# Kernel optimization log

Measured on AMD Instinct MI355X. Metric: run time of the kernel, lower is better.

## Reference

```python
import math
import jax
import jax.numpy as jnp
from jax import lax

D_MODEL = 1024
BATCH = 8
SEQ = 4096
DEPTH = 4

MEM_LEN = 256
MAX_POS_OFFSET = 4096

DN_HEADS = 4
DN_HEAD_DIM = 128
DN_KEY_DIM = DN_HEADS * DN_HEAD_DIM
DN_QKV_DIM = 3 * DN_KEY_DIM
DN_CONV = 4
DN_CHUNK = 64

SW_HEADS = 8
SW_HEAD_DIM = 64
SW_DIM = SW_HEADS * SW_HEAD_DIM
SW_BRANCHES = ((128, 1), (512, 4), (2048, 16))
SW_BLOCK = 128
ROPE_THETA = 10000.0

IN_SPLITS = (DN_QKV_DIM, DN_KEY_DIM, DN_HEADS, DN_HEADS, SW_DIM, SW_DIM, SW_DIM)
HYB_IN = sum(IN_SPLITS)
HYB_MIX = DN_KEY_DIM + SW_DIM

S5_GROUP = 16
S5_GROUPS = D_MODEL // S5_GROUP
S5_STATE = 64

X_HEADS = 4
X_HEAD_DIM = D_MODEL // X_HEADS

FFN_HIDDEN = -(-8 * D_MODEL // (3 * 256)) * 256

N_EVEN = (DEPTH + 1) // 2
N_ODD = DEPTH // 2
DEEPNORM_ALPHA = (2 * DEPTH) ** 0.25
DEEPNORM_BETA = (8 * DEPTH) ** -0.25
LN_EPS = 1e-5
RMS_EPS = 1e-6


def _split_points(sizes):
    pts, acc = [], 0
    for s in sizes[:-1]:
        acc += s
        pts.append(acc)
    return pts


def layer_norm(x, g, b):
    xf = x.astype(jnp.float32)
    mu = xf.mean(-1, keepdims=True)
    var = jnp.square(xf - mu).mean(-1, keepdims=True)
    return (xf - mu) * lax.rsqrt(var + LN_EPS) * g.astype(jnp.float32) + b.astype(jnp.float32)


def post_norm(h, sub, g, b):
    return layer_norm(DEEPNORM_ALPHA * h.astype(jnp.float32) + sub.astype(jnp.float32), g, b).astype(h.dtype)


def rms_norm(x, g):
    xf = x.astype(jnp.float32)
    return xf * lax.rsqrt(jnp.mean(xf * xf, -1, keepdims=True) + RMS_EPS) * g.astype(jnp.float32)


def l2_normalize(x):
    xf = x.astype(jnp.float32)
    return xf * lax.rsqrt(jnp.sum(xf * xf, -1, keepdims=True) + RMS_EPS)


def causal_depthwise_conv(x, w):
    k, c = w.shape
    return lax.conv_general_dilated(
        x, w.astype(x.dtype)[:, None, :], window_strides=(1,), padding=[(k - 1, 0)],
        dimension_numbers=('NWC', 'WIO', 'NWC'), feature_group_count=c)


def rope(x, pos):
    d = x.shape[-1]
    inv_freq = ROPE_THETA ** (-jnp.arange(0, d, 2, dtype=jnp.float32) / d)
    ang = pos.astype(jnp.float32)[..., None] * inv_freq
    cos, sin = jnp.cos(ang)[:, :, None, :], jnp.sin(ang)[:, :, None, :]
    xf = x.astype(jnp.float32)
    x1, x2 = xf[..., : d // 2], xf[..., d // 2:]
    return jnp.concatenate([x1 * cos - x2 * sin, x2 * cos + x1 * sin], -1).astype(x.dtype)


def gated_delta_rule(q, k, v, g, beta):
    bsz, s, h, dk = q.shape
    dv = v.shape[-1]
    c = DN_CHUNK
    n = s // c

    def chunk(t):
        return t.reshape(bsz, n, c, h, -1).transpose(0, 3, 1, 2, 4)

    q = chunk(q) * (dk ** -0.5)
    k = chunk(k)
    v = chunk(v)
    g = jnp.cumsum(chunk(g[..., None])[..., 0], axis=-1)
    beta = chunk(beta[..., None])[..., 0]
    causal = jnp.tril(jnp.ones((c, c), dtype=bool))
    strict = jnp.tril(jnp.ones((c, c), dtype=bool), -1)
    decay = jnp.exp(jnp.where(causal, g[..., :, None] - g[..., None, :], -jnp.inf))
    k_beta = k * beta[..., None]
    lower = jnp.where(strict, jnp.einsum('bhnid,bhnjd->bhnij', k_beta, k), 0.0) * decay
    eye = jnp.eye(c, dtype=jnp.float32)
    rhs = jnp.concatenate([v * beta[..., None], k_beta * jnp.exp(g)[..., None]], axis=-1)
    sol = lax.linalg.triangular_solve(lower + eye, rhs, left_side=True, lower=True,
                                      unit_diagonal=True)
    u, w = sol[..., :dv], sol[..., dv:]
    intra = jnp.einsum('bhnid,bhnjd->bhnij', q, k) * decay
    q_dec = q * jnp.exp(g)[..., None]
    g_last = g[..., -1]
    k_dec = k * jnp.exp(g_last[..., None] - g)[..., None]

    def step(state, inp):
        q_c, w_c, u_c, k_c, a_c, gl = inp
        v_new = u_c - jnp.einsum('bhcd,bhde->bhce', w_c, state)
        out = (jnp.einsum('bhcd,bhde->bhce', q_c, state)
               + jnp.einsum('bhij,bhje->bhie', a_c, v_new))
        state = state * jnp.exp(gl)[..., None, None] + jnp.einsum('bhcd,bhce->bhde', k_c, v_new)
        return state, out

    xs = tuple(jnp.moveaxis(t, 2, 0) for t in (q_dec, w, u, k_dec, intra, g_last))
    state0 = jnp.zeros((bsz, h, dk, dv), jnp.float32)
    _, out = lax.scan(step, state0, xs)
    return out.transpose(1, 0, 3, 2, 4).reshape(bsz, s, h, dv)


def gated_deltanet(qkv, z, b_logit, a_logit, conv_w, a_log, dt_bias, norm_g):
    bsz, s, _ = qkv.shape
    qkv = jax.nn.silu(causal_depthwise_conv(qkv, conv_w))
    q, k, v = jnp.split(qkv, [DN_KEY_DIM, 2 * DN_KEY_DIM], axis=-1)
    heads = lambda t: t.reshape(bsz, s, DN_HEADS, DN_HEAD_DIM)
    q = l2_normalize(heads(q))
    k = l2_normalize(heads(k))
    v = heads(v).astype(jnp.float32)
    beta = jax.nn.sigmoid(b_logit.astype(jnp.float32))
    g = -jnp.exp(a_log.astype(jnp.float32)) * jax.nn.softplus(
        a_logit.astype(jnp.float32) + dt_bias.astype(jnp.float32))
    o = gated_delta_rule(q, k, v, g, beta)
    o = rms_norm(o, norm_g) * jax.nn.silu(heads(z).astype(jnp.float32))
    return o.reshape(bsz, s, DN_KEY_DIM)


def dilated_branch(q, k, v, window, dilation):
    bsz, s, h, d = q.shape
    steps = window // dilation
    span = dilation * SW_BLOCK
    s_pad = -(-s // span) * span
    length = s_pad // dilation
    nb = length // SW_BLOCK

    def to_blocks(t):
        t = jnp.pad(t, ((0, 0), (0, s_pad - s), (0, 0), (0, 0)))
        t = t.reshape(bsz, length, dilation, h, -1).transpose(0, 2, 1, 3, 4)
        return t.reshape(bsz, dilation, nb, SW_BLOCK, h, -1)

    def with_prev(t):
        prev = jnp.pad(t, ((0, 0), (0, 0), (1, 0), (0, 0), (0, 0), (0, 0)))[:, :, :-1]
        return jnp.concatenate([prev, t], axis=3)

    def from_blocks(t):
        t = t.reshape(bsz, dilation, length, h, -1).transpose(0, 2, 1, 3, 4)
        return t.reshape(bsz, s_pad, h, -1)[:, :s]

    qb = to_blocks(q)
    kw = with_prev(to_blocks(k))
    vw = with_prev(to_blocks(v))
    scores = jnp.einsum('brnqhd,brnkhd->brnhqk', qb, kw,
                        preferred_element_type=jnp.float32) * (d ** -0.5)
    qi = jnp.arange(SW_BLOCK)[:, None] + SW_BLOCK
    kj = jnp.arange(2 * SW_BLOCK)[None, :]
    dist = qi - kj
    blk = jnp.arange(nb)[:, None, None]
    valid = (dist >= 0) & (dist <= steps) & (blk * SW_BLOCK + kj - SW_BLOCK >= 0)
    scores = jnp.where(valid[None, None, :, None], scores, -jnp.inf)
    m = scores.max(-1, keepdims=True)
    p = jnp.exp(scores - m)
    l = p.sum(-1)
    o = jnp.einsum('brnhqk,brnkhd->brnqhd', p, vw.astype(jnp.float32))
    o = o / jnp.swapaxes(l, -1, -2)[..., None]
    lse = jnp.swapaxes(m[..., 0] + jnp.log(l), -1, -2)
    return from_blocks(o), from_blocks(lse[..., None])[..., 0]


def dilated_attention(q, k, v, pos):
    q = rope(q, pos)
    k = rope(k, pos)
    outs, lses = [], []
    for window, dilation in SW_BRANCHES:
        o, lse = dilated_branch(q, k, v, window, dilation)
        outs.append(o)
        lses.append(lse)
    wts = jax.nn.softmax(jnp.stack(lses), axis=0)[..., None]
    return jnp.sum(jnp.stack(outs) * wts, axis=0)


def delta_dilated_mixer(h, positions, w_in, conv_w, a_log, dt_bias, norm_g, w_out):
    bsz, s, _ = h.shape
    proj = h @ w_in
    dn_qkv, dn_z, dn_b, dn_a, sw_q, sw_k, sw_v = jnp.split(proj, _split_points(IN_SPLITS), axis=-1)
    a_out = gated_deltanet(dn_qkv, dn_z, dn_b, dn_a, conv_w, a_log, dt_bias, norm_g)
    heads = lambda t: t.reshape(bsz, s, SW_HEADS, SW_HEAD_DIM)
    b_out = dilated_attention(heads(sw_q), heads(sw_k), heads(sw_v), positions).reshape(bsz, s, SW_DIM)
    mixed = jnp.concatenate([a_out, b_out], axis=-1).astype(h.dtype)
    return mixed @ w_out


def _lin_rec_combine(e1, e2):
    a1, b1 = e1
    a2, b2 = e2
    return a1 * a2, a2 * b1 + b2


def s5_mixer(u, a_re, a_im, log_dt, b_re, b_im, c_re, c_im, d_skip, w_o, w_g):
    bsz, s, d = u.shape
    uf = u.astype(jnp.float32)
    ug = uf.reshape(bsz, s, S5_GROUPS, S5_GROUP)
    f32 = jnp.float32
    a = lax.complex(a_re.astype(f32), a_im.astype(f32))
    dt = jnp.exp(log_dt.astype(f32))[:, None]
    a_bar = jnp.exp(a * dt)
    b_bar = ((a_bar - 1.0) / a)[..., None] * lax.complex(b_re.astype(f32), b_im.astype(f32))
    bu = jnp.einsum('gph,bsgh->bsgp', b_bar, ug.astype(jnp.complex64))
    a_seq = jnp.broadcast_to(a_bar, (1, s) + a_bar.shape)
    _, states = lax.associative_scan(_lin_rec_combine, (a_seq, bu), axis=1)
    y = (jnp.einsum('ghp,bsgp->bsgh', c_re.astype(f32), states.real)
         - jnp.einsum('ghp,bsgp->bsgh', c_im.astype(f32), states.imag))
    y = y.reshape(bsz, s, d) + d_skip.astype(f32) * uf
    hid = jax.nn.gelu(y).astype(u.dtype)
    return (hid @ w_o) * jax.nn.sigmoid(hid @ w_g)


def memory_cross_attention(h, mem, wq, wk, wv, wo):
    bsz, s, _ = h.shape
    m = mem.shape[1]
    q = (h @ wq).reshape(bsz, s, X_HEADS, X_HEAD_DIM)
    k = (mem @ wk).reshape(bsz, m, X_HEADS, X_HEAD_DIM)
    v = (mem @ wv).reshape(bsz, m, X_HEADS, X_HEAD_DIM)
    scores = jnp.einsum('bqhd,bkhd->bhqk', q, k, preferred_element_type=jnp.float32) * (X_HEAD_DIM ** -0.5)
    p = jax.nn.softmax(scores, axis=-1)
    o = jnp.einsum('bhqk,bkhd->bqhd', p, v.astype(jnp.float32)).reshape(bsz, s, D_MODEL)
    return o.astype(h.dtype) @ wo


def swiglu(h, wg, wu, wd):
    return (jax.nn.silu(h @ wg) * (h @ wu)) @ wd


def setup_inputs(seed: int = 0) -> dict:
    key = jax.random.key(seed)
    keys = iter(jax.random.split(key, 48))
    f32 = jnp.float32

    def nrm(shape, scale):
        return jax.random.normal(next(keys), shape, f32) * scale

    def uni(shape, lo, hi):
        return jax.random.uniform(next(keys), shape, f32, lo, hi)

    def gain(shape):
        return 1.0 + nrm(shape, 0.02)
# ... rest of the reference not shown
```

## Files before the change

### kernel.hip

```cpp
#include <hip/hip_runtime.h>
#include <hip/hip_cooperative_groups.h>
#include <cstdio>
namespace cg = cooperative_groups;
#ifndef USE_XATTN_MFMA
#define USE_XATTN_MFMA 1
#endif
#ifndef USE_S5_GEMM
#define USE_S5_GEMM 1
#endif
#ifndef USE_DIL_MFMA
#define USE_DIL_MFMA 1
#endif

typedef unsigned short bf16_t;
using bf16x8 = __attribute__((ext_vector_type(8))) short;
using f32x4 = __attribute__((ext_vector_type(4))) float;
#define DI __device__ __forceinline__

constexpr int T_ = 32768, S_ = 4096;
constexpr size_t MiB = (size_t)1 << 20;
constexpr size_t SZ_SQ = (size_t)1024 * 1024, SZ_WIN = (size_t)3712 * 1024, SZ_GLU = (size_t)2048 * 1024,
                 SZ_GU = (size_t)5632 * 1024, SZ_WD = (size_t)1024 * 2816;
constexpr size_t SZ_COMMON = 4 * SZ_SQ + SZ_GU + SZ_WD;
constexpr size_t W_EVEN0 = 4 * SZ_COMMON;
// ... 550 lines not shown
    bf16_t* ub = u_g + ci * 8192;
    const float eg = eg_g[ci];
    bf16x8 sb[4];
#pragma unroll
    for (int s = 0; s < 4; ++s) sb[s] = pack8(S[2 * s], S[2 * s + 1]);
    f32x4 vn[4];
#pragma unroll
    for (int it = 0; it < 4; ++it) {
      f32x4 a = {0.f, 0.f, 0.f, 0.f};
#pragma unroll
      for (int s = 0; s < 4; ++s) a = MFMA16(*(const bf16x8*)(wl + (it * 16 + l15) * 136 + s * 32 + quad * 8), sb[s], a);
#pragma unroll
      for (int r = 0; r < 4; ++r) vn[it][r] = bf2f(ul[(it * 16 + quad * 4 + r) * 72 + wave * 16 + l15]) - a[r];
    }
    bf16x8 vb[2];
    vb[0] = pack8(vn[0], vn[1]); vb[1] = pack8(vn[2], vn[3]);
#pragma unroll
    for (int it = 0; it < 4; ++it) {
      f32x4 a = {0.f, 0.f, 0.f, 0.f};
#pragma unroll
      for (int s = 0; s < 4; ++s) a = MFMA16(*(const bf16x8*)(ql + (it * 16 + l15) * 136 + s * 32 + quad * 8), sb[s], a);
#pragma unroll
      for (int s = 0; s < 2; ++s) a = MFMA16(*(const bf16x8*)(il + (it * 16 + l15) * 72 + s * 32 + quad * 8), vb[s], a);
#pragma unroll
      for (int r = 0; r < 4; ++r) ub[(it * 16 + quad * 4 + r) * 128 + e0] = f2bf(a[r]);
    }
#pragma unroll
    for (int mt = 0; mt < 8; ++mt) {
      f32x4 a = S[mt];
      a[0] *= eg; a[1] *= eg; a[2] *= eg; a[3] *= eg;
#pragma unroll
      for (int s = 0; s < 2; ++s) a = MFMA16(*(const bf16x8*)(kl + (mt * 16 + l15) * 72 + s * 32 + quad * 8), vb[s], a);
      S[mt] = a;
    }
    __syncthreads();
    if (n + 1 < 64) CH_LSTORE();
    __syncthreads();
  }
}

DI void phase_mix(const Params& p, int i, bf16_t* smem) {
  if (BID() < 64) { dn_chain_item(p, BID(), smem); return; }
  phase_dil_attn(p, BID() - 64, GDIM() - 64);
}

DI void phase_dn_post(const Params& p, int i) {
  const bf16_t* ob = (const bf16_t*)(p.ws + OFF_UB);
  bf16_t* z = (bf16_t*)(p.ws + OFF_Z);
  const float* ng = p.dn_norm_g + i * 128;
  const int wave = TID() >> 6, lane = TID() & 63;
  const int N = T_ * 4;
  for (int base = BID() * 4; base < N; base += GDIM() * 4) {
    const int item = base + wave;
    const int t = item >> 2, h = item & 3, b = t >> 12, sidx = t & 4095;
    const size_t g = (size_t)item * 128 + lane * 2;
    const size_t og = ((size_t)((b * 4 + h) * 64 + (sidx >> 6))) * 8192 + (sidx & 63) * 128 + lane * 2;
    unsigned ov = *(const unsigned*)(ob + og), zv = *(const unsigned*)(z + g);
    float o0 = bf2f((bf16_t)(ov & 0xffff)), o1 = bf2f((bf16_t)(ov >> 16));
    float z0 = bf2f((bf16_t)(zv & 0xffff)), z1 = bf2f((bf16_t)(zv >> 16));
    float ms = wave_sum(o0 * o0 + o1 * o1) * (1.f / 128.f);
    float rr = rsqrtf(ms + 1e-6f);
    float r0 = o0 * rr * ng[lane * 2] * siluf_(z0), r1 = o1 * rr * ng[lane * 2 + 1] * siluf_(z1);
    *(unsigned*)(z + g) = pack2(r0, r1);
  }
}

struct MixLoad {
  const bf16_t* a; const bf16_t* b;
  DI uint4 operator()(int row, int ks, int kc) const {
    const unsigned off = (unsigned)((row * 512 + (ks & 7) * 64 + kc) * 2);
    return *(const uint4*)((const char*)((ks < 8) ? a : b) + off);
  }
};

DI void phase_wout(const Params& p, int i, bf16_t* smem) {
  const bf16_t* W = (const bf16_t*)(p.ws + OFF_W) + W_EVEN0 + (size_t)i * (SZ_WIN + SZ_SQ) + SZ_WIN;
  MixLoad al{(const bf16_t*)(p.ws + OFF_Z), (const bf16_t*)(p.ws + OFF_SWQ)};
  PlainLoad bl{W, 1024};
  {
    gemm_stream(256, 8, 16, al, bl, [&](f32x4 (&acc)[4][4], int rb, int cb) { epi_resid(p, acc, rb, cb); }, smem);
  }
}

DI void phase_ln(const Params& p, const float* g, const float* b) {
  const int wave = TID() >> 6, lane = TID() & 63;
  bf16_t* hb = (bf16_t*)(p.ws + OFF_HB);
  for (int row = BID() * 4 + wave; row < T_; row += GDIM() * 4) {
    float4* y = (float4*)(p.out + (size_t)row * 1024);
    float4 v[4];
    float s = 0.f;
#pragma unroll
    for (int i = 0; i < 4; ++i) { v[i] = y[lane + 64 * i]; s += v[i].x + v[i].y + v[i].z + v[i].w; }
    const float mu = wave_sum(s) * (1.f / 1024.f);
    float q = 0.f;
#pragma unroll
    for (int i = 0; i < 4; ++i) { float a = v[i].x - mu, b2 = v[i].y - mu, c = v[i].z - mu, d = v[i].w - mu; q += a * a + b2 * b2 + c * c + d * d; }
    const float rstd = rsqrtf(wave_sum(q) * (1.f / 1024.f) + 1e-5f);
#pragma unroll
    for (int i = 0; i < 4; ++i) {
      float4 gg = ((const float4*)g)[lane + 64 * i], bb = ((const float4*)b)[lane + 64 * i];
      float4 o;
      o.x = (v[i].x - mu) * rstd * gg.x + bb.x; o.y = (v[i].y - mu) * rstd * gg.y + bb.y;
      o.z = (v[i].z - mu) * rstd * gg.z + bb.z; o.w = (v[i].w - mu) * rstd * gg.w + bb.w;
      y[lane + 64 * i] = o;
      uint2 ob; ob.x = pack2(o.x, o.y); ob.y = pack2(o.z, o.w);
      ((uint2*)(hb + (size_t)row * 1024))[lane + 64 * i] = ob;
    }
  }
}

DI void phase_s5_naive(const Params& p, int i) {
  const int wave = TID() >> 6, lane = TID() & 63;
  bf16_t* hid = (bf16_t*)(p.ws + OFF_HID);
  for (int base = BID() * 4; base < 512; base += GDIM() * 4) {
    const int item = base + wave, b = item >> 6, g = item & 63;
    const int gp = (i * 64 + g) * 64 + lane;
    const double dt = exp((double)p.s5_log_dt[i * 64 + g]);
    const double are = p.s5_a_re[gp], aim = p.s5_a_im[gp];
    const double lr = are * dt, li = aim * dt;
    const double kk = rint(li * 0.15915494309189535);
    const double red = li - kk * 6.283185307179586;
    const double e = exp(lr);
    const double abr = e * cos(red), abi = e * sin(red);
    const double den = are * are + aim * aim;
    const double nr = abr - 1.0, ni = abi;
    const double cfr = (nr * are + ni * aim) / den, cfi = (ni * are - nr * aim) / den;
    float bbr[16], bbi[16], cr[16], ci[16];
#pragma unroll
    for (int h = 0; h < 16; ++h) {
      const double br = p.s5_b_re[(size_t)gp * 16 + h], bi = p.s5_b_im[(size_t)gp * 16 + h];
      bbr[h] = (float)(cfr * br - cfi * bi); bbi[h] = (float)(cfr * bi + cfi * br);
      cr[h] = p.s5_c_re[((size_t)(i * 64 + g) * 16 + h) * 64 + lane];
      ci[h] = p.s5_c_im[((size_t)(i * 64 + g) * 16 + h) * 64 + lane];
    }
    const float ar = (float)abr, ai = (float)abi;
    const float dsk = p.s5_d[i * 1024 + g * 16 + (lane & 15)];
    float sr = 0.f, si = 0.f;
#pragma unroll 1
    for (int t = 0; t < S_; ++t) {
      const size_t row = (size_t)(b * S_ + t);
      const float4* up = (const float4*)(p.out + row * 1024 + g * 16);
      float u[16];
#pragma unroll
      for (int j = 0; j < 4; ++j) { float4 v = up[j]; u[4 * j] = v.x; u[4 * j + 1] = v.y; u[4 * j + 2] = v.z; u[4 * j + 3] = v.w; }
      float bur = 0.f, bui = 0.f;
#pragma unroll
      for (int h = 0; h < 16; ++h) { bur += bbr[h] * u[h]; bui += bbi[h] * u[h]; }
      const float nsr = ar * sr - ai * si + bur, nsi = ar * si + ai * sr + bui;
      sr = nsr; si = nsi;
      float yk = 0.f, uk = 0.f;
#pragma unroll
      for (int h = 0; h < 16; ++h) {
        float v = wave_sum(cr[h] * sr - ci[h] * si);
        if (lane == h) { yk = v; uk = u[h]; }
      }
      if (lane < 16) hid[row * 1024 + g * 16 + lane] = f2bf(gelu_tanh(yk + dsk * uk));
    }
  }
}

DI void phase_s5_tables(const Params& p, int i, float* smem) {
  float2* pw = (float2*)smem;
  float2* bb = pw + 64 * 33;
  float2* cc = bb + 64 * 16;
  bf16_t* Ktab = (bf16_t*)(p.ws + OFF_KTAB); bf16_t* Etab = (bf16_t*)(p.ws + OFF_ETAB); bf16_t* Gtab = (bf16_t*)(p.ws + OFF_GTAB);
  float2* AL = (float2*)(p.ws + OFF_AL);
  const int tid = TID();
  for (int item = BID(); item < 512; item += GDIM()) {
    const int g = item >> 3, part = item & 7;
    const double dt = exp((double)p.s5_log_dt[i * 64 + g]);
    for (int e = tid; e < 64 * 33; e += 256) {
      const int pp = e / 33, n = e - pp * 33;
      const double are = p.s5_a_re[(i * 64 + g) * 64 + pp], aim = p.s5_a_im[(i * 64 + g) * 64 + pp];
      const double lr = are * dt * n, li = aim * dt * n;
      const double k = rint(li * 0.15915494309189535);
      const double red = li - k * 6.283185307179586;
      const double ex = exp(lr);
      pw[e] = make_float2((float)(ex * cos(red)), (float)(ex * sin(red)));
    }
    for (int e = tid; e < 1024; e += 256) {
      const int pp = e >> 4;
      const int gp = (i * 64 + g) * 64 + pp;
      const double are = p.s5_a_re[gp], aim = p.s5_a_im[gp];
      const double lr = are * dt, li = aim * dt;
      const double k = rint(li * 0.15915494309189535);
      const double red = li - k * 6.283185307179586;
      const double ex = exp(lr);
      const double nr = ex * cos(red) - 1.0, ni = ex * sin(red);
      const double den = are * are + aim * aim;
      const double cfr = (nr * are + ni * aim) / den, cfi = (ni * are - nr * aim) / den;
      const double br = p.s5_b_re[(size_t)gp * 16 + (e & 15)], bi = p.s5_b_im[(size_t)gp * 16 + (e & 15)];
// ... 77 lines not shown
    auto al = [=](int row, int ks, int kc) -> uint4 {
      if (ks < nT) {
        const int k = ks * 64 + kc, sidx = k >> 4, hi0 = k & 15, t = row >> 4, ho = row & 15;
        if (t >= sidx) return *(const uint4*)((const char*)Ktab + (unsigned)(((((g * 32 + (t - sidx)) * 16 + ho) * 16) + hi0) * 2));
        return make_uint4(0, 0, 0, 0);
      }
      return *(const uint4*)((const char*)Gtab + (unsigned)((((g * 512 + row) * 128) + (ks - nT) * 64 + kc) * 2));
    };
    auto bl = [=](int n, int ks, int kc) -> uint4 {
      if (ks < nT) {
        const int k = ks * 64 + kc, sidx = k >> 4, hi0 = k & 15;
        return *(const uint4*)((const char*)hb + (unsigned)(((b * 4096 + n * 32 + sidx) * 1024 + g * 16 + hi0) * 2));
      }
      return *(const uint4*)((const char*)sin_ + (unsigned)((((g * 1024 + b * 128 + n) * 128) + (ks - nT) * 64 + kc) * 2));
    };
    gemm_tile(0, mtile * 128, nT + 2, bl, al, [&](f32x4 (&acc)[4][4], int rb, int cb) {
      const int lane = TID() & 63, l15 = lane & 15, quad = lane >> 4;
      const float4 dsk = *(const float4*)(p.s5_d + i * 1024 + g * 16 + quad * 4);
#pragma unroll
      for (int mt = 0; mt < 4; ++mt)
#pragma unroll
        for (int nt = 0; nt < 4; ++nt) {
          const int t = (cb + nt * 16) >> 4, n = rb + mt * 16 + l15;
          const size_t tok = (size_t)b * 4096 + n * 32 + t;
          const float4 u = *(const float4*)(p.out + tok * 1024 + g * 16 + quad * 4);
          u32x2 v;
          v[0] = pack2(gelu_tanh(acc[mt][nt][0] + dsk.x * u.x), gelu_tanh(acc[mt][nt][1] + dsk.y * u.y));
          v[1] = pack2(gelu_tanh(acc[mt][nt][2] + dsk.z * u.z), gelu_tanh(acc[mt][nt][3] + dsk.w * u.w));
          *(u32x2*)(hid + tok * 1024 + g * 16 + quad * 4) = v;
        }
    }, smem);
  }
}

DI void phase_glu(const Params& p, int i, bf16_t* smem) {
  const bf16_t* W = (const bf16_t*)(p.ws + OFF_W) + W_ODD0 + (size_t)i * SZ_GLU;
  PlainLoad al{(const bf16_t*)(p.ws + OFF_HID), 1024}, bl{W, 1024};
  {
    gemm_stream(256, 16, 16, al, bl, [&](f32x4 (&acc)[4][4], int rb, int cb) {
      const int lane = TID() & 63, l15 = lane & 15, quad = lane >> 4;
#pragma unroll
      for (int mt = 0; mt < 4; ++mt)
#pragma unroll
        for (int np = 0; np < 2; ++np) {
          float4* ptr = (float4*)(p.out + (size_t)(rb + mt * 16 + l15) * 1024 + (cb >> 1) + np * 16 + quad * 4);
          float4 h = *ptr;
          h.x = ALPHA * h.x + acc[mt][2 * np][0] * sigmoidf_(acc[mt][2 * np + 1][0]);
          h.y = ALPHA * h.y + acc[mt][2 * np][1] * sigmoidf_(acc[mt][2 * np + 1][1]);
          h.z = ALPHA * h.z + acc[mt][2 * np][2] * sigmoidf_(acc[mt][2 * np + 1][2]);
          h.w = ALPHA * h.w + acc[mt][2 * np][3] * sigmoidf_(acc[mt][2 * np + 1][3]);
          *ptr = h;
        }
    }, smem);
  }
}

DI void phase_xproj(const Params& p, int l, bf16_t* smem) {
  const bf16_t* wc = (const bf16_t*)(p.ws + OFF_W) + (size_t)l * SZ_COMMON;
  {
    PlainLoad al{(const bf16_t*)(p.ws + OFF_HB), 1024}, bl{wc, 1024};
    bf16_t* q = (bf16_t*)(p.ws + OFF_XQ);
    gemm_stream(256, 8, 16, al, bl, [&](f32x4 (&acc)[4][4], int rb, int cb) { epi_bf16(q, 1024, acc, rb, cb); }, smem);
  }
  {
    const float* memf = p.mem;
    auto al = [=](int row, int ks, int kc) -> uint4 {
      const float4* src = (const float4*)((const char*)memf + (unsigned)((row * 1024 + ks * 64 + kc) * 4));
      float4 a = src[0], b2 = src[1];
      return make_uint4(pack2(a.x, a.y), pack2(a.z, a.w), pack2(b2.x, b2.y), pack2(b2.z, b2.w));
    };
    bf16_t* kx = (bf16_t*)(p.ws + OFF_KX); bf16_t* vx = (bf16_t*)(p.ws + OFF_VX);
    for_tiles(16, 16, [&](int mi, int ni) {
      const bool isv = ni >= 8;
      PlainLoad bl{isv ? (wc + 2 * SZ_SQ) : (wc + SZ_SQ), 1024};
      gemm_tile(mi * 128, (ni & 7) * 128, 16, al, bl, [&](f32x4 (&acc)[4][4], int rb, int cb) {
        if (!isv) { epi_bf16(kx, 1024, acc, rb, cb); return; }
        const int lane = TID() & 63, l15 = lane & 15, quad = lane >> 4;
#pragma unroll
        for (int mt = 0; mt < 4; ++mt)
#pragma unroll
          for (int nt = 0; nt < 4; ++nt) {
            const int row = rb + mt * 16 + l15, col = cb + nt * 16 + quad * 4;
            const int b = row >> 8, key = row & 255, h = col >> 8, d = col & 255;
            bf16_t* dst = vx + ((size_t)((b * 4 + h) * 256 + d)) * 256 + key;
#pragma unroll
            for (int r = 0; r < 4; ++r) dst[r * 256] = f2bf(acc[mt][nt][r]);
          }
      }, smem);
    });
  }
}


DI void phase_xattn(const Params& p) {
  const int wave = TID() >> 6, lane = TID() & 63, l15 = lane & 15, quad = lane >> 4;
  const bf16_t* q = (const bf16_t*)(p.ws + OFF_XQ); const bf16_t* kx = (const bf16_t*)(p.ws + OFF_KX); const bf16_t* vxT = (const bf16_t*)(p.ws + OFF_VX);
  bf16_t* xo = (bf16_t*)(p.ws + OFF_XO);
  for (int item = BID(); item < 2048; item += GDIM()) {
    const int b = item >> 8, h = (item >> 6) & 3, qb = item & 63;
    const size_t tq = (size_t)b * 4096 + qb * 64 + wave * 16 + l15;
    bf16x8 qf[8];
#pragma unroll
    for (int ks = 0; ks < 8; ++ks) qf[ks] = *(const bf16x8*)(q + tq * 1024 + h * 256 + ks * 32 + quad * 8);
    f32x4 s[16];
#pragma unroll
    for (int mt = 0; mt < 16; ++mt) {
      const bf16_t* kp = kx + (size_t)(b * 256 + mt * 16 + l15) * 1024 + h * 256 + quad * 8;
      f32x4 a = {0.f, 0.f, 0.f, 0.f};
#pragma unroll
      for (int ks = 0; ks < 8; ++ks) a = MFMA16(*(const bf16x8*)(kp + ks * 32), qf[ks], a);
      s[mt] = a;
      if (mt & 1) __builtin_amdgcn_sched_barrier(0);
    }
    float m = -1e30f;
#pragma unroll
    for (int mt = 0; mt < 16; ++mt)
#pragma unroll
      for (int r = 0; r < 4; ++r) m = fmaxf(m, s[mt][r]);
    m = fmaxf(m, __shfl_xor(m, 16)); m = fmaxf(m, __shfl_xor(m, 32));
    const float c1 = 0.0625f * 1.4426950408889634f;
    float l = 0.f;
#pragma unroll
    for (int mt = 0; mt < 16; ++mt)
#pragma unroll
      for (int r = 0; r < 4; ++r) { float pv = exp2f((s[mt][r] - m) * c1); s[mt][r] = pv; l += pv; }
    l += __shfl_xor(l, 16); l += __shfl_xor(l, 32);
    f32x4 o[16];
#pragma unroll
    for (int dt = 0; dt < 16; ++dt) o[dt] = f32x4{0.f, 0.f, 0.f, 0.f};
#pragma unroll
    for (int s2 = 0; s2 < 8; ++s2) {
      const bf16x8 pf = pack8(s[2 * s2], s[2 * s2 + 1]);
#pragma unroll
      for (int dt = 0; dt < 16; ++dt) {
        const bf16_t* vp = vxT + ((size_t)((b * 4 + h) * 256 + dt * 16 + l15)) * 256 + s2 * 32 + quad * 4;
        u32x2 lo = *(const u32x2*)vp, hi = *(const u32x2*)(vp + 16);
        u32x4 t; t[0] = lo[0]; t[1] = lo[1]; t[2] = hi[0]; t[3] = hi[1];
        o[dt] = MFMA16(__builtin_bit_cast(bf16x8, t), pf, o[dt]);
      }
      __builtin_amdgcn_sched_barrier(0);
    }
    const float il = 1.f / l;
#pragma unroll
    for (int dt = 0; dt < 16; ++dt) {
      u32x2 v; v[0] = pack2(o[dt][0] * il, o[dt][1] * il); v[1] = pack2(o[dt][2] * il, o[dt][3] * il);
      *(u32x2*)(xo + tq * 1024 + h * 256 + dt * 16 + quad * 4) = v;
    }
  }
}

template <int R, int NT>
DI void dil_branch(const bf16_t* swk, const bf16_t* swv, size_t rowbase, int h, int tok0, const bf16x8 (&qf)[2], float& m, float& l, f32x4 (&o)[4],
                   int l15, int quad) {
  constexpr int U = 16 / R, W = 128 * R;
  f32x4 s[NT];
#pragma unroll
  for (int kt = 0; kt < NT; ++kt) {
    int kap = tok0 - W + R * (kt * 16 + l15);
    kap = min(max(kap, 0), 4095);
    const bf16_t* kp = swk + (rowbase + kap) * 512 + h * 64 + quad * 8;
    f32x4 a = {0.f, 0.f, 0.f, 0.f};
    a = MFMA16(*(const bf16x8*)kp, qf[0], a);
    a = MFMA16(*(const bf16x8*)(kp + 32), qf[1], a);
    s[kt] = a;
    if ((kt & 3) == 3) __builtin_amdgcn_sched_barrier(0);
  }
  float mx = m;
  const float c1 = 0.125f * 1.4426950408889634f;
#pragma unroll
  for (int kt = 0; kt < NT; ++kt)
#pragma unroll
    for (int r2 = 0; r2 < 4; ++r2) {
      const int c = kt * 16 + quad * 4 + r2;
      const int dist = U * l15 + 128 - c;
      const int kap = tok0 - W + R * c;
      const bool ok = (dist >= 0) && (dist <= 128) && (kap >= 0);
      const float v = ok ? s[kt][r2] * c1 : -1e30f;
      s[kt][r2] = v; mx = fmaxf(mx, v);
    }
  mx = fmaxf(mx, __shfl_xor(mx, 16)); mx = fmaxf(mx, __shfl_xor(mx, 32));
  const float corr = exp2f(m - mx);
  m = mx; l *= corr;
#pragma unroll
  for (int dt = 0; dt < 4; ++dt) { o[dt][0] *= corr; o[dt][1] *= corr; o[dt][2] *= corr; o[dt][3] *= corr; }
#pragma unroll
  for (int kt = 0; kt < NT; ++kt)
#pragma unroll
    for (int r2 = 0; r2 < 4; ++r2) { float pv = exp2f(s[kt][r2] - mx); s[kt][r2] = pv; l += pv; }
  constexpr int NS = (NT + 1) / 2;
#pragma unroll
  for (int s2 = 0; s2 < NS; ++s2) {
    const f32x4 z4 = {0.f, 0.f, 0.f, 0.f};
    const bf16x8 pf = pack8(s[2 * s2], (2 * s2 + 1 < NT) ? s[(2 * s2 + 1 < NT) ? 2 * s2 + 1 : 0] : z4);
    u32x2 vv[8];
#pragma unroll
    for (int j = 0; j < 8; ++j) {
      const int c = (2 * s2 + (j >> 2)) * 16 + quad * 4 + (j & 3);
      int kap = tok0 - W + R * c;
      kap = min(max(kap, 0), 4095);
      vv[j] = *(const u32x2*)(swv + (rowbase + kap) * 512 + h * 64 + 4 * l15);
    }
#pragma unroll
    for (int t4 = 0; t4 < 4; ++t4) {
      u32x4 t;
#pragma unroll
      for (int m = 0; m < 4; ++m) {
        const unsigned a = vv[2 * m][t4 >> 1], b2 = vv[2 * m + 1][t4 >> 1];
        t[m] = (t4 & 1) ? ((a >> 16) | (b2 & 0xffff0000u)) : ((a & 0xffffu) | (b2 << 16));
      }
      o[t4] = MFMA16(__builtin_bit_cast(bf16x8, t), pf, o[t4]);
    }
    __builtin_amdgcn_sched_barrier(0);
  }
}

DI void phase_dil_attn(const Params& p, int first, int nblk) {
  const int wave = TID() >> 6, lane = TID() & 63, l15 = lane & 15, quad = lane >> 4;
  bf16_t* swq = (bf16_t*)(p.ws + OFF_SWQ); const bf16_t* swk = (const bf16_t*)(p.ws + OFF_SWK); const bf16_t* swv = (const bf16_t*)(p.ws + OFF_SWV);
  for (int item = first; item < 4096; item += nblk) {
    const int b = item >> 9, h = (item >> 6) & 7, G = (item >> 2) & 15, sub = item & 3;
    const int tok0 = G * 256 + sub * 4 + wave;
    const size_t rowbase = (size_t)b * 4096;
    const size_t tq = rowbase + tok0 + 16 * l15;
// ... 68 lines not shown
DI unsigned xb_add(unsigned* p, unsigned v) { return __hip_atomic_fetch_add(p, v, __ATOMIC_RELAXED, __HIP_MEMORY_SCOPE_AGENT); }
DI unsigned xb_xcc_id() { return (unsigned)__builtin_amdgcn_s_getreg((3 << 11) | 20) & 0xFu; }
#define XB_SPIN(cond, bar) do { unsigned _sp = 0; while (cond) { __builtin_amdgcn_s_sleep(1); \
    if ((++_sp & 255u) == 0u) { if (xb_ld(&(bar)[XB_TMO])) break; if (_sp > XB_SPIN_CAP) { atomicAdd(&(bar)[XB_TMO], 1u); break; } } } } while (0)
struct XcdBarrier { unsigned* bar; unsigned x; volatile LAS unsigned* st; };
DI XcdBarrier xcd_barrier_post(unsigned* bar, volatile LAS unsigned* st) {
  XcdBarrier b; b.bar = bar; b.x = xb_xcc_id(); b.st = st;
  if (threadIdx.x == 0) (void)xb_add(&bar[XB_XCNT(b.x)], 1u);
  return b;
}
DI void xcd_barrier_complete(unsigned* bar, unsigned x, unsigned& nloc, unsigned& nx) {
  const unsigned G = gridDim.x * gridDim.y * gridDim.z;
  unsigned sum, cnt, mine, sp = 0u;
  for (;;) {
    sum = 0u; cnt = 0u; mine = 0u;
#pragma unroll
    for (unsigned j = 0; j < 16; ++j) { const unsigned c = xb_ld(&bar[XB_XCNT(j)]); sum += c; cnt += (c > 0u) ? 1u : 0u; mine = (j == x) ? c : mine; }
    if (sum == G) break;
    __builtin_amdgcn_s_sleep(1);
    if ((++sp & 255u) == 0u) { if (xb_ld(&bar[XB_TMO])) break; if (sp > XB_SPIN_CAP) { atomicAdd(&bar[XB_TMO], 1u); break; } }
  }
  nloc = mine > 0u ? mine : 1u; nx = cnt > 0u ? cnt : 1u;
}
DI void xcd_barrier(const XcdBarrier& b) {
  asm volatile("s_waitcnt vmcnt(0)" ::: "memory");
  __syncthreads();
  if (threadIdx.x == 0) {
    unsigned* bar = b.bar;
    __builtin_amdgcn_s_waitcnt(0);
    unsigned nloc = b.st[0], nx = b.st[1];
    if (nloc == 0u) { xcd_barrier_complete(bar, b.x, nloc, nx); b.st[0] = nloc; b.st[1] = nx; }
    const unsigned old = xb_add(&bar[XB_XSUB(b.x)], 1u);
    const unsigned gen = old / nloc;
    if (old + 1u == (gen + 1u) * nloc) {
      __builtin_amdgcn_fence(__ATOMIC_RELEASE, "agent");
      asm volatile("s_waitcnt vmcnt(0)" ::: "memory");
      const unsigned og = xb_add(&bar[XB_TOP], 1u);
      const unsigned tg = og / nx;
      if (og + 1u == (tg + 1u) * nx) xb_add(&bar[XB_TOPGEN], 1u);
      else XB_SPIN(xb_ld(&bar[XB_TOPGEN]) == tg, bar);
      __builtin_amdgcn_fence(__ATOMIC_ACQUIRE, "agent");
      xb_add(&bar[XB_XGEN(b.x)], 1u);
      asm volatile("s_waitcnt vmcnt(0)" ::: "memory");
    } else {
      XB_SPIN(xb_ld(&bar[XB_XGEN(b.x)]) == gen, bar);
      __builtin_amdgcn_fence(__ATOMIC_ACQUIRE, "agent");
      asm volatile("s_waitcnt vmcnt(0)" ::: "memory");
    }
  }
  __syncthreads();
}

__global__ void __launch_bounds__(256, 2) fwd_megakernel(Params p) {
  cg::grid_group grid = cg::this_grid();
  __shared__ __attribute__((aligned(16))) char smem_raw[2 * 2 * 128 * LDT * 2];
  bf16_t* sm16 = (bf16_t*)smem_raw; float* sm32 = (float*)smem_raw;

  __shared__ uint4 xb_words;
  if (threadIdx.x == 0) xb_words = make_uint4(0u, 0u, 0u, 0u);
  __syncthreads();
  XcdBarrier xb = xcd_barrier_post((unsigned*)(p.ws + OFF_BAR), (volatile LAS unsigned*)&xb_words);
  phase_prologue(p, sm32);
  grid.sync();
  for (int l = 0; l < 4; ++l) {
    const int i = l >> 1;
    if ((l & 1) == 0) {
      phase_proj(p, i, sm16); xcd_barrier(xb);
      phase_dn_prep(p, i, smem_raw); xcd_barrier(xb);
      phase_mix(p, i, sm16); xcd_barrier(xb);
      phase_dn_post(p, i); xcd_barrier(xb);
      phase_wout(p, i, sm16); xcd_barrier(xb);
    } else {
#if USE_S5_GEMM
      phase_s5_tables(p, i, sm32); xcd_barrier(xb);
      phase_s5_end(p, sm16); xcd_barrier(xb);
      phase_s5_y(p, i, sm16); xcd_barrier(xb);
#else
      phase_s5_naive(p, i); xcd_barrier(xb);
#endif
      phase_glu(p, i, sm16); xcd_barrier(xb);
    }
    phase_ln(p, p.ln_mix_g + l * 1024, p.ln_mix_b + l * 1024); xcd_barrier(xb);
    phase_xproj(p, l, sm16); xcd_barrier(xb);
    phase_xattn(p); xcd_barrier(xb);
    phase_xo(p, l, sm16); xcd_barrier(xb);
    phase_ln(p, p.ln_x_g + l * 1024, p.ln_x_b + l * 1024); xcd_barrier(xb);
    phase_ffn_gu(p, l, sm16); xcd_barrier(xb);
    phase_ffn_down(p, l, sm16); xcd_barrier(xb);
    phase_ln(p, p.ln_ffn_g + l * 1024, p.ln_ffn_b + l * 1024); xcd_barrier(xb);
  }
}

extern "C" void kernel_launch(void* const* d_in, const int* in_sizes, int n_in, void* d_out, int out_size, void* d_ws, size_t ws_size,
                              hipStream_t stream) {
  static int grid_blocks = 0;
  if (!grid_blocks) {
    int dev = 0, cus = 0, per_cu = 0;
    hipGetDevice(&dev);
    hipDeviceGetAttribute(&cus, hipDeviceAttributeMultiprocessorCount, dev);
    hipOccupancyMaxActiveBlocksPerMultiprocessor(&per_cu, fwd_megakernel, 256, 0);
    if (per_cu > 2) per_cu = 2;
    if (per_cu < 1) per_cu = 1;
    grid_blocks = cus * per_cu;
    grid_blocks -= grid_blocks % 8;
  }
  Params p{};
  const float** pf = (const float**)&p;
  for (int i = 0; i < 32; ++i) pf[i] = (const float*)d_in[i];
  p.pos = (const int*)d_in[2];
  p.out = (float*)d_out; p.ws = (char*)d_ws;
  hipMemsetAsync((char*)d_ws + OFF_BAR, 0, XCD_BAR_WORDS * sizeof(unsigned), stream);
  void* args[] = {&p};
  hipError_t e = hipLaunchCooperativeKernel((void*)fwd_megakernel, dim3(grid_blocks), dim3(256), args, 0, stream);
  if (e != hipSuccess) fprintf(stderr, "cooperative launch failed: %s (grid %d)\n", hipGetErrorString(e), grid_blocks);
}
```

Before: 10.34 ms.

## Stage cross-attention K/V through double-buffered LDS and batch LayerNorm rows per wave

Cross-attention no longer reads K and V straight from global memory inside the MFMA loops. Each block now loads 64-key chunks into padded LDS buffers, prefetching the next chunk into registers while computing on the current one. The V tile is written with a permuted key order (`kperm`) so each lane can read a contiguous 8-element fragment from LDS. The LayerNorm phase processes four rows per wave and loads gamma and beta once per group of rows, so more loads are in flight. In exchange the attention loop adds LDS traffic and block-wide syncs and uses more registers.

New measurement: 9.310 ms. 1.11x faster.

```diff
diff --git a/kernel.hip b/kernel.hip
--- a/kernel.hip
+++ b/kernel.hip
@@ -656,31 +656,42 @@
   }
 }
 
+template <int R>
+DI void ln_rows(const Params& p, int row0, const float* g, const float* b, int lane) {
+  bf16_t* hb = (bf16_t*)(p.ws + OFF_HB);
+  float4 v[R][4];
+#pragma unroll
+  for (int j = 0; j < R; ++j)
+#pragma unroll
+    for (int i = 0; i < 4; ++i) v[j][i] = ((const float4*)(p.out + (size_t)(row0 + j) * 1024))[lane + 64 * i];
+  float4 gg[4], bb[4];
+#pragma unroll
+  for (int i = 0; i < 4; ++i) { gg[i] = ((const float4*)g)[lane + 64 * i]; bb[i] = ((const float4*)b)[lane + 64 * i]; }
+#pragma unroll
+  for (int j = 0; j < R; ++j) {
+    float s = 0.f;
+#pragma unroll
+    for (int i = 0; i < 4; ++i) s += v[j][i].x + v[j][i].y + v[j][i].z + v[j][i].w;
+    const float mu = wave_sum(s) * (1.f / 1024.f);
+    float q = 0.f;
+#pragma unroll
+    for (int i = 0; i < 4; ++i) { float a = v[j][i].x - mu, b2 = v[j][i].y - mu, c = v[j][i].z - mu, d = v[j][i].w - mu; q += a * a + b2 * b2 + c * c + d * d; }
+    const float rstd = rsqrtf(wave_sum(q) * (1.f / 1024.f) + 1e-5f);
+    float4* y = (float4*)(p.out + (size_t)(row0 + j) * 1024);
+#pragma unroll
+    for (int i = 0; i < 4; ++i) {
+      float4 o;
+      o.x = (v[j][i].x - mu) * rstd * gg[i].x + bb[i].x; o.y = (v[j][i].y - mu) * rstd * gg[i].y + bb[i].y;
+      o.z = (v[j][i].z - mu) * rstd * gg[i].z + bb[i].z; o.w = (v[j][i].w - mu) * rstd * gg[i].w + bb[i].w;
+      y[lane + 64 * i] = o;
+      uint2 ob; ob.x = pack2(o.x, o.y); ob.y = pack2(o.z, o.w);
+      ((uint2*)(hb + (size_t)(row0 + j) * 1024))[lane + 64 * i] = ob;
+    }
+  }
+}
 DI void phase_ln(const Params& p, const float* g, const float* b) {
   const int wave = TID() >> 6, lane = TID() & 63;
-  bf16_t* hb = (bf16_t*)(p.ws + OFF_HB);
-  for (int row = BID() * 4 + wave; row < T_; row += GDIM() * 4) {
-    float4* y = (float4*)(p.out + (size_t)row * 1024);
-    float4 v[4];
-    float s = 0.f;
-#pragma unroll
-    for (int i = 0; i < 4; ++i) { v[i] = y[lane + 64 * i]; s += v[i].x + v[i].y + v[i].z + v[i].w; }
-    const float mu = wave_sum(s) * (1.f / 1024.f);
-    float q = 0.f;
-#pragma unroll
-    for (int i = 0; i < 4; ++i) { float a = v[i].x - mu, b2 = v[i].y - mu, c = v[i].z - mu, d = v[i].w - mu; q += a * a + b2 * b2 + c * c + d * d; }
-    const float rstd = rsqrtf(wave_sum(q) * (1.f / 1024.f) + 1e-5f);
-#pragma unroll
-    for (int i = 0; i < 4; ++i) {
-      float4 gg = ((const float4*)g)[lane + 64 * i], bb = ((const float4*)b)[lane + 64 * i];
-      float4 o;
-      o.x = (v[i].x - mu) * rstd * gg.x + bb.x; o.y = (v[i].y - mu) * rstd * gg.y + bb.y;
-      o.z = (v[i].z - mu) * rstd * gg.z + bb.z; o.w = (v[i].w - mu) * rstd * gg.w + bb.w;
-      y[lane + 64 * i] = o;
-      uint2 ob; ob.x = pack2(o.x, o.y); ob.y = pack2(o.z, o.w);
-      ((uint2*)(hb + (size_t)row * 1024))[lane + 64 * i] = ob;
-    }
-  }
+  for (int row = (BID() * 4 + wave) * 4; row < T_; row += GDIM() * 16) ln_rows<4>(p, row, g, b, lane);
 }
 
 DI void phase_s5_naive(const Params& p, int i) {
@@ -924,7 +935,7 @@
           for (int nt = 0; nt < 4; ++nt) {
             const int row = rb + mt * 16 + l15, col = cb + nt * 16 + quad * 4;
             const int b = row >> 8, key = row & 255, h = col >> 8, d = col & 255;
-            bf16_t* dst = vx + ((size_t)((b * 4 + h) * 256 + d)) * 256 + key;
+            bf16_t* dst = vx + ((size_t)((b * 4 + h) * 256 + d)) * 256 + kperm(key);
 #pragma unroll
             for (int r = 0; r < 4; ++r) dst[r * 256] = f2bf(acc[mt][nt][r]);
           }
@@ -934,25 +945,46 @@
 }
 
 
-DI void phase_xattn(const Params& p) {
-  const int wave = TID() >> 6, lane = TID() & 63, l15 = lane & 15, quad = lane >> 4;
+DI void phase_xattn(const Params& p, bf16_t* smem) {
+  const int tid = TID(), wave = tid >> 6, lane = tid & 63, l15 = lane & 15, quad = lane >> 4;
   const bf16_t* q = (const bf16_t*)(p.ws + OFF_XQ); const bf16_t* kx = (const bf16_t*)(p.ws + OFF_KX); const bf16_t* vxT = (const bf16_t*)(p.ws + OFF_VX);
   bf16_t* xo = (bf16_t*)(p.ws + OFF_XO);
+  uint4 rg0, rg1, rg2, rg3, rg4, rg5, rg6, rg7;
+#define XA_KLOAD(c_) do { const bf16_t* s_ = kx + (size_t)(b * 256 + (c_) * 64 + (tid >> 5)) * 1024 + h * 256 + (tid & 31) * 8; \
+    rg0 = *(const uint4*)(s_); rg1 = *(const uint4*)(s_ + 8 * 1024); rg2 = *(const uint4*)(s_ + 16 * 1024); rg3 = *(const uint4*)(s_ + 24 * 1024); \
+    rg4 = *(const uint4*)(s_ + 32 * 1024); rg5 = *(const uint4*)(s_ + 40 * 1024); rg6 = *(const uint4*)(s_ + 48 * 1024); rg7 = *(const uint4*)(s_ + 56 * 1024); } while (0)
+#define XA_KSTORE(buf_) do { bf16_t* d_ = (buf_) + (tid >> 5) * 264 + (tid & 31) * 8; \
+    *(uint4*)(d_) = rg0; *(uint4*)(d_ + 8 * 264) = rg1; *(uint4*)(d_ + 16 * 264) = rg2; *(uint4*)(d_ + 24 * 264) = rg3; \
+    *(uint4*)(d_ + 32 * 264) = rg4; *(uint4*)(d_ + 40 * 264) = rg5; *(uint4*)(d_ + 48 * 264) = rg6; *(uint4*)(d_ + 56 * 264) = rg7; } while (0)
+#define XA_VLOAD(c_) do { const bf16_t* s_ = vxT + ((size_t)((b * 4 + h) * 256 + (tid >> 3))) * 256 + (c_) * 64 + (tid & 7) * 8; \
+    rg0 = *(const uint4*)(s_); rg1 = *(const uint4*)(s_ + 32 * 256); rg2 = *(const uint4*)(s_ + 64 * 256); rg3 = *(const uint4*)(s_ + 96 * 256); \
+    rg4 = *(const uint4*)(s_ + 128 * 256); rg5 = *(const uint4*)(s_ + 160 * 256); rg6 = *(const uint4*)(s_ + 192 * 256); rg7 = *(const uint4*)(s_ + 224 * 256); } while (0)
+#define XA_VSTORE(buf_) do { bf16_t* d_ = (buf_) + (tid >> 3) * 72 + (tid & 7) * 8; \
+    *(uint4*)(d_) = rg0; *(uint4*)(d_ + 32 * 72) = rg1; *(uint4*)(d_ + 64 * 72) = rg2; *(uint4*)(d_ + 96 * 72) = rg3; \
+    *(uint4*)(d_ + 128 * 72) = rg4; *(uint4*)(d_ + 160 * 72) = rg5; *(uint4*)(d_ + 192 * 72) = rg6; *(uint4*)(d_ + 224 * 72) = rg7; } while (0)
   for (int item = BID(); item < 2048; item += GDIM()) {
     const int b = item >> 8, h = (item >> 6) & 3, qb = item & 63;
     const size_t tq = (size_t)b * 4096 + qb * 64 + wave * 16 + l15;
+    XA_KLOAD(0);
     bf16x8 qf[8];
 #pragma unroll
     for (int ks = 0; ks < 8; ++ks) qf[ks] = *(const bf16x8*)(q + tq * 1024 + h * 256 + ks * 32 + quad * 8);
+    XA_KSTORE(smem);
+    __syncthreads();
     f32x4 s[16];
 #pragma unroll
-    for (int mt = 0; mt < 16; ++mt) {
-      const bf16_t* kp = kx + (size_t)(b * 256 + mt * 16 + l15) * 1024 + h * 256 + quad * 8;
-      f32x4 a = {0.f, 0.f, 0.f, 0.f};
-#pragma unroll
-      for (int ks = 0; ks < 8; ++ks) a = MFMA16(*(const bf16x8*)(kp + ks * 32), qf[ks], a);
-      s[mt] = a;
-      if (mt & 1) __builtin_amdgcn_sched_barrier(0);
+    for (int c = 0; c < 4; ++c) {
+      const bf16_t* cur = smem + (c & 1) * 18432; bf16_t* nxt = smem + ((c + 1) & 1) * 18432;
+      if (c < 3) XA_KLOAD(c + 1); else XA_VLOAD(0);
+#pragma unroll
+      for (int m4 = 0; m4 < 4; ++m4) {
+        f32x4 a = {0.f, 0.f, 0.f, 0.f};
+#pragma unroll
+        for (int ks = 0; ks < 8; ++ks) a = MFMA16(*(const bf16x8*)(cur + (m4 * 16 + l15) * 264 + ks * 32 + quad * 8), qf[ks], a);
+        s[c * 4 + m4] = a;
+      }
+      if (c < 3) XA_KSTORE(nxt); else XA_VSTORE(nxt);
+      __syncthreads();
     }
     float m = -1e30f;
 #pragma unroll
@@ -971,16 +1003,17 @@
 #pragma unroll
     for (int dt = 0; dt < 16; ++dt) o[dt] = f32x4{0.f, 0.f, 0.f, 0.f};
 #pragma unroll
-    for (int s2 = 0; s2 < 8; ++s2) {
-      const bf16x8 pf = pack8(s[2 * s2], s[2 * s2 + 1]);
-#pragma unroll
-      for (int dt = 0; dt < 16; ++dt) {
-        const bf16_t* vp = vxT + ((size_t)((b * 4 + h) * 256 + dt * 16 + l15)) * 256 + s2 * 32 + quad * 4;
-        u32x2 lo = *(const u32x2*)vp, hi = *(const u32x2*)(vp + 16);
-        u32x4 t; t[0] = lo[0]; t[1] = lo[1]; t[2] = hi[0]; t[3] = hi[1];
-        o[dt] = MFMA16(__builtin_bit_cast(bf16x8, t), pf, o[dt]);
-      }
-      __builtin_amdgcn_sched_barrier(0);
+    for (int c = 0; c < 4; ++c) {
+      const bf16_t* cur = smem + (c & 1) * 18432; bf16_t* nxt = smem + ((c + 1) & 1) * 18432;
+      if (c < 3) XA_VLOAD(c + 1);
+#pragma unroll
+      for (int s2 = 0; s2 < 2; ++s2) {
+        const bf16x8 pf = pack8(s[4 * c + 2 * s2], s[4 * c + 2 * s2 + 1]);
+#pragma unroll
+        for (int dt = 0; dt < 16; ++dt) o[dt] = MFMA16(*(const bf16x8*)(cur + (dt * 16 + l15) * 72 + s2 * 32 + quad * 8), pf, o[dt]);
+      }
+      if (c < 3) XA_VSTORE(nxt);
+      __syncthreads();
     }
     const float il = 1.f / l;
 #pragma unroll
@@ -1215,7 +1248,7 @@
     }
     phase_ln(p, p.ln_mix_g + l * 1024, p.ln_mix_b + l * 1024); xcd_barrier(xb);
     phase_xproj(p, l, sm16); xcd_barrier(xb);
-    phase_xattn(p); xcd_barrier(xb);
+    phase_xattn(p, sm16); xcd_barrier(xb);
     phase_xo(p, l, sm16); xcd_barrier(xb);
     phase_ln(p, p.ln_x_g + l * 1024, p.ln_x_b + l * 1024); xcd_barrier(xb);
     phase_ffn_gu(p, l, sm16); xcd_barrier(xb);
```
